# Optimization experiments

Measured on AMD Instinct MI355X. Metric: run time of the kernel, lower is better.

## Reference

```python
import jax, jax.numpy as jnp
from jax import lax

D_MODEL = 1024
BATCH = 4
SEQ = 4096
DEPTH = 2

GRID_W = 64
CTX_LEN = 256
EPS = 1e-6
ROPE_BASE = 10000.0

CONV_CH = 256
CONV_K = 31
RET_HEADS = 4
RET_DK = 64
RET_DV = 64
RET_CHUNK = 64
MLA_HEADS = 8
MLA_Q_RANK = 256
MLA_KV_RANK = 128
MLA_NOPE = 64
MLA_ROPE = 32
MLA_V = 64
D_MIX = CONV_CH + RET_HEADS * RET_DV + MLA_HEADS * MLA_V
PROJ_SIZES = (2 * CONV_CH, RET_HEADS * RET_DK, RET_HEADS * RET_DK, RET_HEADS * RET_DV, RET_HEADS * RET_DV,
              MLA_Q_RANK, MLA_KV_RANK, MLA_ROPE)
D_IN = 2 * CONV_CH + 2 * RET_HEADS * RET_DK + 2 * RET_HEADS * RET_DV + MLA_Q_RANK + MLA_KV_RANK + MLA_ROPE
D_FF = ((8 * D_MODEL // 3 + 255) // 256) * 256
ATTN_BLOCK = 128


def rmsnorm(x, g):
    xf = x.astype(jnp.float32)
    y = xf * lax.rsqrt(jnp.mean(xf * xf, axis=-1, keepdims=True) + EPS)
    return (y * g.astype(jnp.float32)).astype(x.dtype)


def layernorm(x, g, b):
    xf = x.astype(jnp.float32)
    mu = jnp.mean(xf, axis=-1, keepdims=True)
    var = jnp.mean(jnp.square(xf - mu), axis=-1, keepdims=True)
    y = (xf - mu) * lax.rsqrt(var + EPS)
    return (y * g.astype(jnp.float32) + b.astype(jnp.float32)).astype(x.dtype)


def modulate(h, shift, scale):
    return h * (1.0 + scale[:, None, :]) + shift[:, None, :]


def _rotate_half_axis(x, pos):
    f = x.shape[-1] // 2
    inv = ROPE_BASE ** (-jnp.arange(f, dtype=jnp.float32) / f)
    ang = pos.astype(jnp.float32)[:, None] * inv[None, :]
    cos = jnp.cos(ang)[None, :, None, :]
    sin = jnp.sin(ang)[None, :, None, :]
    xf = x.astype(jnp.float32)
    x1, x2 = xf[..., :f], xf[..., f:]
    return jnp.concatenate([x1 * cos - x2 * sin, x1 * sin + x2 * cos], axis=-1).astype(x.dtype)


def rope_2d(x, row, col):
    h = x.shape[-1] // 2
    return jnp.concatenate([_rotate_half_axis(x[..., :h], row), _rotate_half_axis(x[..., h:], col)], axis=-1)


def split_proj(p):
    B, T, _ = p.shape
    parts = []
    off = 0
    for s in PROJ_SIZES:
        parts.append(p[..., off:off + s])
        off += s
    a, q, k, v, g, cq, ckv, kr = parts
    q = q.reshape(B, T, RET_HEADS, RET_DK)
    k = k.reshape(B, T, RET_HEADS, RET_DK) * (RET_DK ** -0.5)
    v = v.reshape(B, T, RET_HEADS, RET_DV)
    return a, q, k, v, g, cq, ckv, kr


def conv_module(a, w_dw, b_dw, ln_g, ln_b):
    u, gt = jnp.split(a, 2, axis=-1)
    y = u * jax.nn.sigmoid(gt)
    y = lax.conv_general_dilated(y, w_dw[:, None, :], window_strides=(1,),
                                 padding=[(CONV_K // 2, CONV_K // 2)],
                                 dimension_numbers=('NWC', 'WIO', 'NWC'),
                                 feature_group_count=CONV_CH) + b_dw
    return jax.nn.silu(layernorm(y, ln_g, ln_b))


def retention_dir(q, k, v, log_g, s0, strict):
    B, T, H, DK = q.shape
    DV = v.shape[-1]
    C = RET_CHUNK
    N = T // C

    def chunks(t):
        return t.astype(jnp.float32).reshape(B, N, C, H, t.shape[-1]).transpose(1, 0, 3, 2, 4)

    qc, kc, vc = chunks(q), chunks(k), chunks(v)
    lg = log_g.astype(jnp.float32)[:, None]
    idx = jnp.arange(C, dtype=jnp.float32)
    diff = idx[:, None] - idx[None, :]
    mask = (diff > 0) if strict else (diff >= 0)
    dmat = jnp.where(mask[None], jnp.exp(lg[:, :, None] * jnp.maximum(diff, 0.0)[None]), 0.0)
    xi = jnp.exp(lg * (idx + 1.0))[:, :, None]
    zeta = jnp.exp(lg * (C - 1.0 - idx))[:, :, None]
    g_chunk = jnp.exp(lg * C)[:, :, None]

    def step(s, inp):
        qi, ki, vi = inp
        inner = jnp.einsum('bhcd,bhmd->bhcm', qi, ki) * dmat
        o = jnp.einsum('bhcm,bhmv->bhcv', inner, vi) + jnp.einsum('bhcd,bhdv->bhcv', qi, s) * xi
        s = s * g_chunk + jnp.einsum('bhmd,bhmv->bhdv', ki * zeta, vi)
        return s, o

    s, o = lax.scan(step, s0, (qc, kc, vc))
    o = o.transpose(1, 0, 3, 2, 4).reshape(B, T, H, DV)
    return o, s


def retention_bidir(q, k, v, log_g, s_fwd, s_bwd):
    o_f, sf = retention_dir(q, k, v, log_g[0], s_fwd, False)
    o_b, sb = retention_dir(q[:, ::-1], k[:, ::-1], v[:, ::-1], log_g[1], s_bwd, True)
    return o_f + o_b[:, ::-1], sf, sb


def retention_final_states(k, v, log_g):
    T = k.shape[1]
    pos = jnp.arange(T, dtype=jnp.float32)
    lg = log_g.astype(jnp.float32)
    wf = jnp.exp(lg[0][None, :] * (T - 1.0 - pos)[:, None])
    wb = jnp.exp(lg[1][None, :] * pos[:, None])
    kf = k.astype(jnp.float32)
    vf = v.astype(jnp.float32)
    sf = jnp.einsum('bthd,th,bthv->bhdv', kf, wf, vf)
    sb = jnp.einsum('bthd,th,bthv->bhdv', kf, wb, vf)
    return sf, sb


def head_groupnorm(o, g):
    B, T, H, DV = o.shape
    mu = jnp.mean(o, axis=-1, keepdims=True)
    var = jnp.mean(jnp.square(o - mu), axis=-1, keepdims=True)
    y = ((o - mu) * lax.rsqrt(var + EPS)).reshape(B, T, H * DV)
    return y * g.astype(jnp.float32)


def mla_q(cq, q_norm_g, w_uq, row, col):
    B, T, _ = cq.shape
    q = (rmsnorm(cq, q_norm_g) @ w_uq).reshape(B, T, MLA_HEADS, MLA_NOPE + MLA_ROPE)
    q_nope, q_rope = q[..., :MLA_NOPE], q[..., MLA_NOPE:]
    if row is not None:
        q_rope = rope_2d(q_rope, row, col)
    return jnp.concatenate([q_nope, q_rope], axis=-1)


def mla_kv(ckv, kr, kv_norm_g, w_ukv, row, col):
    B, T, _ = ckv.shape
    kv = (rmsnorm(ckv, kv_norm_g) @ w_ukv).reshape(B, T, MLA_HEADS, MLA_NOPE + MLA_V)
    k_nope, v = kv[..., :MLA_NOPE], kv[..., MLA_NOPE:]
    kr = kr[:, :, None, :]
    if row is not None:
        kr = rope_2d(kr, row, col)
    k = jnp.concatenate([k_nope, jnp.broadcast_to(kr, (B, T, MLA_HEADS, MLA_ROPE))], axis=-1)
    return k, v


def block_attention(q, k, v):
    B, T, H, dq = q.shape
    dv = v.shape[-1]
    nb = T // ATTN_BLOCK
    scale = dq ** -0.5
    qb = q.reshape(B, nb, ATTN_BLOCK, H, dq).transpose(1, 0, 2, 3, 4)

    def one(qi):
        s = jnp.einsum('bqhd,bkhd->bhqk', qi, k).astype(jnp.float32) * scale
        p = jax.nn.softmax(s, axis=-1).astype(v.dtype)
        return jnp.einsum('bhqk,bkhd->bqhd', p, v)

    o = lax.map(one, qb)
    return o.transpose(1, 0, 2, 3, 4).reshape(B, T, H * dv)


def mixer_out(a, o_ret, g, att, conv_w, conv_b, conv_ln_g, conv_ln_b, ret_gn_g, w_out):
    y_conv = conv_module(a, conv_w, conv_b, conv_ln_g, conv_ln_b)
    y_ret = head_groupnorm(o_ret, ret_gn_g).astype(g.dtype) * jax.nn.silu(g)
    return jnp.concatenate([y_conv, y_ret, att], axis=-1) @ w_out


def swiglu(h, w1, w2):
    u, gt = jnp.split(h @ w1, 2, axis=-1)
    return (jax.nn.silu(gt) * u) @ w2


def setup_inputs(seed: int = 0) -> dict:
    key = jax.random.key(seed)
    ks = iter(jax.random.split(key, 32))
    L = DEPTH

    def nrm(shape, scale):
        return jax.random.normal(next(ks), shape, jnp.float32) * scale

    def gain(n):
        return 1.0 + nrm((L, n), 0.02)

    base = jnp.log1p(-jnp.power(2.0, -5.0 - jnp.arange(RET_HEADS, dtype=jnp.float32)))
    return {
        "x": nrm((BATCH, SEQ, D_MODEL), 1.0),
        "c": nrm((BATCH, D_MODEL), 1.0),
        "ctx": nrm((BATCH, CTX_LEN, D_MODEL), 1.0),
        "c_ctx": nrm((D_MODEL,), 1.0),
        "mod_w": nrm((L, D_MODEL, 6 * D_MODEL), 0.5 * D_MODEL ** -0.5),
        "mod_b": nrm((L, 6 * D_MODEL), 0.02),
        "pre1_g": gain(D_MODEL),
        "post1_g": gain(D_MODEL),
        "pre2_g": gain(D_MODEL),
        "post2_g": gain(D_MODEL),
        "w_in": nrm((L, D_MODEL, D_IN), D_MODEL ** -0.5),
        "conv_w": nrm((L, CONV_K, CONV_CH), CONV_K ** -0.5),
        "conv_b": nrm((L, CONV_CH), 0.02),
        "conv_ln_g": gain(CONV_CH),
        "conv_ln_b": nrm((L, CONV_CH), 0.02),
        "ret_log_decay": base[None, None, :] * jnp.exp(nrm((L, 2, RET_HEADS), 0.1)),
        "ret_gn_g": gain(RET_HEADS * RET_DV),
        "mla_q_norm_g": gain(MLA_Q_RANK),
        "mla_w_uq": nrm((L, MLA_Q_RANK, MLA_HEADS * (MLA_NOPE + MLA_ROPE)), MLA_Q_RANK ** -0.5),
        "mla_kv_norm_g": gain(MLA_KV_RANK),
        "mla_w_ukv": nrm((L, MLA_KV_RANK, MLA_HEADS * (MLA_NOPE + MLA_V)), MLA_KV_RANK ** -0.5),
        "w_out": nrm((L, D_MIX, D_MODEL), D_MIX ** -0.5),
        "ffn_w_in": nrm((L, D_MODEL, 2 * D_FF), D_MODEL ** -0.5),
        "ffn_w_out": nrm((L, D_FF, D_MODEL), D_FF ** -0.5),
    }


def reference(x, c, ctx, c_ctx, mod_w, mod_b, pre1_g, post1_g, pre2_g, post2_g, w_in, conv_w, conv_b,
              conv_ln_g, conv_ln_b, ret_log_decay, ret_gn_g, mla_q_norm_g, mla_w_uq, mla_kv_norm_g, mla_w_ukv,
              w_out, ffn_w_in, ffn_w_out):
    B, T, _ = x.shape
    ROWS = T // GRID_W
    row = jnp.repeat(jnp.arange(ROWS, dtype=jnp.int32), GRID_W)
    col = jnp.tile(jnp.arange(GRID_W, dtype=jnp.int32), ROWS)
    xc = ctx
    for l in range(DEPTH):
        last = l == DEPTH - 1
        sh1, sc1, g1, sh2, sc2, g2 = jnp.split(jax.nn.silu(c) @ mod_w[l] + mod_b[l], 6, axis=-1)
        csh1, csc1, cg1, csh2, csc2, cg2 = jnp.split(jax.nn.silu(c_ctx)[None] @ mod_w[l] + mod_b[l], 6, axis=-1)

        pl = modulate(rmsnorm(x, pre1_g[l]), sh1, sc1) @ w_in[l]
        pc = modulate(rmsnorm(xc, pre1_g[l]), csh1, csc1) @ w_in[l]
        aL, qL, kL, vL, gL, cqL, ckvL, krL = split_proj(pl)
        aC, qC, kC, vC, gC, cqC, ckvC, krC = split_proj(pc)

        lgd = ret_log_decay[l]
        if last:
            sf, sb = retention_final_states(kC, vC, lgd)
        else:
            zeros = jnp.zeros((B, RET_HEADS, RET_DK, RET_DV), jnp.float32)
            oC_ret, sf, sb = retention_bidir(qC, kC, vC, lgd, zeros, zeros)
        oL_ret, _, _ = retention_bidir(rope_2d(qL, row, col), rope_2d(kL, row, col), vL, lgd, sf, sb)

        kmC, vmC = mla_kv(ckvC, krC, mla_kv_norm_g[l], mla_w_ukv[l], None, None)
        kmL, vmL = mla_kv(ckvL, krL, mla_kv_norm_g[l], mla_w_ukv[l], row, col)
        qmL = mla_q(cqL, mla_q_norm_g[l], mla_w_uq[l], row, col)
        attL = block_attention(qmL, jnp.concatenate([kmC, kmL], axis=1), jnp.concatenate([vmC, vmL], axis=1))

        yL = mixer_out(aL, oL_ret, gL, attL, conv_w[l], conv_b[l], conv_ln_g[l], conv_ln_b[l], ret_gn_g[l], w_out[l])
        x = x + g1[:, None, :] * rmsnorm(yL, post1_g[l])
        if not last:
            qmC = mla_q(cqC, mla_q_norm_g[l], mla_w_uq[l], None, None)
            attC = block_attention(qmC, kmC, vmC)
            yC = mixer_out(aC, oC_ret, gC, attC, conv_w[l], conv_b[l], conv_ln_g[l], conv_ln_b[l], ret_gn_g[l], w_out[l])
            xc = xc + cg1[:, None, :] * rmsnorm(yC, post1_g[l])

        hL = swiglu(modulate(rmsnorm(x, pre2_g[l]), sh2, sc2), ffn_w_in[l], ffn_w_out[l])
        x = x + g2[:, None, :] * rmsnorm(hL, post2_g[l])
        if not last:
            hC = swiglu(modulate(rmsnorm(xc, pre2_g[l]), csh2, csc2), ffn_w_in[l], ffn_w_out[l])
            xc = xc + cg2[:, None, :] * rmsnorm(hC, post2_g[l])
    return x
```

## Files before the change

### kernel.hip

```cpp
#include <hip/hip_runtime.h>
#include <hip/hip_cooperative_groups.h>
#include <stdint.h>
#include <cstdio>
namespace cg = cooperative_groups;

typedef unsigned short bf16_t;
typedef __attribute__((ext_vector_type(8))) short bf16x8;
typedef __attribute__((ext_vector_type(16))) float f32x16;
typedef __attribute__((ext_vector_type(4))) unsigned u32x4;

#define DEV __device__ __forceinline__
#define MFMA(a, b, c) __builtin_amdgcn_mfma_f32_32x32x16_bf16((a), (b), (c), 0, 0, 0)

constexpr int DM = 1024;
constexpr int NB = 4;
constexpr int SEQ = 4096;
constexpr int CTXL = 256;
constexpr int NL = NB * SEQ;
constexpr int NC = NB * CTXL;
constexpr int MR = NL + NC;
constexpr int DIN = 1952;
constexpr int PST = 2048;
constexpr int DFF = 2816;
constexpr int SKV = CTXL + SEQ;
constexpr float EPSF = 1e-6f;

constexpr size_t WT_WIN = 0;
constexpr size_t WT_WOUT = WT_WIN + (size_t)2048 * 1024 * 2;
constexpr size_t WT_FIN = WT_WOUT + (size_t)1024 * 1024 * 2;
constexpr size_t WT_FOUT = WT_FIN + (size_t)5632 * 1024 * 2;
constexpr size_t WT_UQ = WT_FOUT + (size_t)1024 * 2816 * 2;
constexpr size_t WT_UKV = WT_UQ + (size_t)1024 * 256 * 2;
constexpr size_t OFF_MODV = WT_UKV + (size_t)1024 * 128 * 2;
constexpr size_t OFF_TAB16 = OFF_MODV + (size_t)2 * 5 * 6144 * 4;
constexpr size_t OFF_TAB8 = OFF_TAB16 + (size_t)64 * 16 * 8;
constexpr size_t OFF_XC = OFF_TAB8 + (size_t)64 * 8 * 8;
constexpr size_t OFF_R1 = OFF_XC + (size_t)NC * DM * 4;
constexpr size_t OFF_P = OFF_R1;
constexpr size_t OFF_KTF = OFF_P + (size_t)MR * PST * 2;
constexpr size_t OFF_KTB = OFF_KTF + (size_t)256 * MR * 2;
constexpr size_t OFF_VRT = OFF_KTB + (size_t)256 * MR * 2;
constexpr size_t OFF_ACT = OFF_R1;
constexpr size_t R1_SIZE = (size_t)MR * DFF * 2;
constexpr size_t OFF_R2 = OFF_R1 + R1_SIZE;
constexpr size_t OFF_ST = OFF_R2;
constexpr size_t OFF_QM = OFF_ST + (size_t)2 * 4 * 4 * 68 * 4096 * 2;
constexpr size_t OFF_QC = OFF_QM + (size_t)NB * 8 * SEQ * 96 * 2;
constexpr size_t OFF_KM = OFF_QC + (size_t)NB * 8 * CTXL * 96 * 2;
constexpr size_t OFF_VT = OFF_KM + (size_t)NB * 8 * SKV * 96 * 2;
constexpr size_t R2_SIZE = (OFF_VT + (size_t)NB * 8 * 64 * SKV * 2) - OFF_R2;
constexpr size_t OFF_Y = OFF_R2;
constexpr size_t OFF_ABUF = OFF_R2 + (size_t)MR * DM * 2;
constexpr size_t OFF_UBUF = OFF_ABUF;
static_assert((size_t)2 * 4 * 4 * 68 * 4096 * 4 <= (size_t)MR * DM * 2, "UBUF");
constexpr size_t OFF_CAT = OFF_R2 + R2_SIZE;
constexpr size_t WS_TOTAL = OFF_CAT + (size_t)MR * DM * 2;
static_assert(OFF_VRT + (size_t)256 * MR * 2 <= OFF_R1 + R1_SIZE, "R1 overflow");
static_assert(OFF_ABUF + (size_t)MR * DM * 2 <= OFF_R2 + R2_SIZE, "R2 overflow");
constexpr size_t OFF_BAR = WS_TOTAL;
static_assert(OFF_BAR + 16384 <= (size_t)256 * 1024 * 1024, "ws overflow");

struct Params {
  const float *x, *c, *ctx, *c_ctx, *mod_w, *mod_b, *pre1_g, *post1_g, *pre2_g, *post2_g, *w_in, *conv_w, *conv_b,
      *conv_ln_g, *conv_ln_b, *ret_log_decay, *ret_gn_g, *mla_q_norm_g, *mla_w_uq, *mla_kv_norm_g, *mla_w_ukv, *w_out,
      *ffn_w_in, *ffn_w_out;
  float* out;
  unsigned char* ws;
  int ph_lo, ph_hi;
};

typedef __bf16 bf16v2_t __attribute__((ext_vector_type(2)));
typedef float f32v2_t __attribute__((ext_vector_type(2)));
DEV unsigned cvtpk(float lo, float hi) {
  f32v2_t v = {lo, hi};
  bf16v2_t b = __builtin_convertvector(v, bf16v2_t);
  return __builtin_bit_cast(unsigned, b);
}
DEV int otid() {
  int t;
  asm volatile("v_mov_b32 %0, %1" : "=v"(t) : "v"((int)threadIdx.x));
  return t;
}
DEV float bf2f(bf16_t u) { return __uint_as_float(((unsigned)u) << 16); }
DEV float bflo(unsigned u) { return __uint_as_float(u << 16); }
DEV float bfhi(unsigned u) { return __uint_as_float(u & 0xffff0000u); }
DEV float siluf(float x) { return x / (1.f + __expf(-x)); }
DEV float wave_sum(float v) {
  v += __shfl_xor(v, 32);
  v += __shfl_xor(v, 16);
  v += __shfl_xor(v, 8);
  v += __shfl_xor(v, 4);
  v += __shfl_xor(v, 2);
  v += __shfl_xor(v, 1);
  return v;
}
DEV int nloc(int reg, int hh) { return (reg & 3) + 8 * (reg >> 2) + 4 * hh; }
DEV void zero16(f32x16& a) {
#pragma unroll
  for (int i = 0; i < 16; i++) a[i] = 0.f;
}

DEV void gemm_main(const bf16_t* __restrict__ A, int lda, const bf16_t* __restrict__ Bt, int ldb, int nk, int m0,
                   int n0, unsigned char* smem, f32x16 (&acc)[2][2]) {
  const int tid = otid(), lane = tid & 63, w = tid >> 6;
  const int wm = w & 1, wn = w >> 1, r = lane & 31, hh = lane >> 5;
  const int lc = tid & 7, lr = tid >> 3;
  const bf16_t* ga = A + (size_t)(m0 + lr) * lda + lc * 8;
  const bf16_t* gb = Bt + (size_t)(n0 + lr) * ldb + lc * 8;
  const size_t sa32 = (size_t)32 * lda, sb32 = (size_t)32 * ldb;
  uint4 xa0, xa1, xa2, xa3, xb0, xb1, xb2, xb3;
  uint4 ya0, ya1, ya2, ya3, yb0, yb1, yb2, yb3;
#define GLOAD(P, ko)                                  \
  P##a0 = *(const uint4*)(ga + (ko));                 \
  P##a1 = *(const uint4*)(ga + sa32 + (ko));          \
  P##a2 = *(const uint4*)(ga + 2 * sa32 + (ko));      \
  P##a3 = *(const uint4*)(ga + 3 * sa32 + (ko));      \
  P##b0 = *(const uint4*)(gb + (ko));                 \
  P##b1 = *(const uint4*)(gb + sb32 + (ko));          \
  P##b2 = *(const uint4*)(gb + 2 * sb32 + (ko));      \
  P##b3 = *(const uint4*)(gb + 3 * sb32 + (ko));
#define LWRITE(P, buf)                                              \
  *(uint4*)(smem + (buf) * 16384 + wofs) = P##a0;                   \
  *(uint4*)(smem + (buf) * 16384 + wofs + 4096) = P##a1;            \
  *(uint4*)(smem + (buf) * 16384 + wofs + 8192) = P##a2;            \
  *(uint4*)(smem + (buf) * 16384 + wofs + 12288) = P##a3;           \
  *(uint4*)(smem + 32768 + (buf) * 16384 + wofs) = P##b0;           \
  *(uint4*)(smem + 32768 + (buf) * 16384 + wofs + 4096) = P##b1;    \
  *(uint4*)(smem + 32768 + (buf) * 16384 + wofs + 8192) = P##b2;    \
  *(uint4*)(smem + 32768 + (buf) * 16384 + wofs + 12288) = P##b3;
#define FRAG(s, A0, A1, B0, B1)                                   \
  {                                                               \
    const int ch = ((2 * (s) + hh) ^ rsw) << 4;                   \
    A0 = *(const bf16x8*)(cB + aoff + ch);                        \
    A1 = *(const bf16x8*)(cB + aoff + 4096 + ch);                 \
    B0 = *(const bf16x8*)(cA + boff + ch);                        \
    B1 = *(const bf16x8*)(cA + boff + 4096 + ch);                 \
  }
#define MM(A0, A1, B0, B1)                \
  acc[0][0] = MFMA(A0, B0, acc[0][0]);    \
  acc[0][1] = MFMA(A0, B1, acc[0][1]);    \
  acc[1][0] = MFMA(A1, B0, acc[1][0]);    \
  acc[1][1] = MFMA(A1, B1, acc[1][1]);
#define COMPUTE(buf)                                              \
  {                                                               \
    const unsigned char* cA = smem + (buf) * 16384;               \
    const unsigned char* cB = smem + 32768 + (buf) * 16384;       \
    bf16x8 pa0, pa1, pb0, pb1, qa0, qa1, qb0, qb1;                \
    FRAG(0, pa0, pa1, pb0, pb1)                                   \
    FRAG(1, qa0, qa1, qb0, qb1)                                   \
    MM(pa0, pa1, pb0, pb1)                                        \
    FRAG(2, pa0, pa1, pb0, pb1)                                   \
    MM(qa0, qa1, qb0, qb1)                                        \
    FRAG(3, qa0, qa1, qb0, qb1)                                   \
    MM(pa0, pa1, pb0, pb1)                                        \
    MM(qa0, qa1, qb0, qb1)                                        \
    __builtin_amdgcn_sched_group_barrier(0x100, 8, 0);            \
    __builtin_amdgcn_sched_group_barrier(0x008, 4, 0);            \
    __builtin_amdgcn_sched_group_barrier(0x100, 4, 0);            \
    __builtin_amdgcn_sched_group_barrier(0x008, 4, 0);            \
    __builtin_amdgcn_sched_group_barrier(0x100, 4, 0);            \
    __builtin_amdgcn_sched_group_barrier(0x008, 8, 0);            \
  }
  const int wofs = lr * 128 + ((lc ^ ((lr >> 1) & 7)) << 4);
  const int rsw = (r >> 1) & 7;
  const int aoff = (wn * 64 + r) * 128;
  const int boff = (wm * 64 + r) * 128;
  GLOAD(y, 0)
  GLOAD(x, 64)
  LWRITE(y, 0)
#pragma unroll
  for (int ni = 0; ni < 2; ni++)
#pragma unroll
    for (int mi = 0; mi < 2; mi++) zero16(acc[ni][mi]);
  __syncthreads();
  for (int kt = 0; kt < nk; kt += 2) {
    if (kt + 2 < nk) { GLOAD(y, (kt + 2) * 64) }
    __builtin_amdgcn_sched_barrier(0);
    COMPUTE(0)
    __builtin_amdgcn_sched_barrier(0);
    LWRITE(x, 1)
    __syncthreads();
    if (kt + 3 < nk) { GLOAD(x, (kt + 3) * 64) }
    __builtin_amdgcn_sched_barrier(0);
    COMPUTE(1)
    __builtin_amdgcn_sched_barrier(0);
    if (kt + 2 < nk) { LWRITE(y, 0) }
    __syncthreads();
  }
#undef GLOAD
#undef LWRITE
#undef COMPUTE
#undef FRAG
#undef MM
}

DEV void store4(bf16_t* dst, float a, float b, float c, float d) {
  uint2 v;
  v.x = cvtpk(a, b);
  v.y = cvtpk(c, d);
  *(uint2*)dst = v;
}

DEV void epi_plain(f32x16 (&acc)[2][2], bf16_t* C, int ldc, int m0, int n0) {
  const int lane = otid() & 63, w = otid() >> 6;
  const int wm = w & 1, wn = w >> 1, r = lane & 31, hh = lane >> 5;
#pragma unroll
  for (int ni = 0; ni < 2; ni++)
#pragma unroll
    for (int mi = 0; mi < 2; mi++) {
      const int m = m0 + wm * 64 + mi * 32 + r;
      const int nt0 = n0 + wn * 64 + ni * 32;
      bf16_t* dst = C + (size_t)m * ldc + nt0 + 4 * hh;
#pragma unroll
      for (int q = 0; q < 4; q++)
        store4(dst + 8 * q, acc[ni][mi][4 * q], acc[ni][mi][4 * q + 1], acc[ni][mi][4 * q + 2], acc[ni][mi][4 * q + 3]);
    }
}

DEV void epi_swiglu(f32x16 (&acc)[2][2], bf16_t* Act, int m0, int n0) {
  const int lane = otid() & 63, w = otid() >> 6;
  const int wm = w & 1, wn = w >> 1, r = lane & 31, hh = lane >> 5;
#pragma unroll
  for (int mi = 0; mi < 2; mi++) {
    const int m = m0 + wm * 64 + mi * 32 + r;
    bf16_t* dst = Act + (size_t)m * DFF + ((n0 + wn * 64) >> 1) + 4 * hh;
#pragma unroll
    for (int q = 0; q < 4; q++) {
      float o[4];
#pragma unroll
      for (int e = 0; e < 4; e++) o[e] = siluf(acc[1][mi][4 * q + e]) * acc[0][mi][4 * q + e];
      store4(dst + 8 * q, o[0], o[1], o[2], o[3]);
    }
  }
}

DEV void epi_win(const Params& p, int l, f32x16 (&acc)[2][2], int m0, int n0) {
  const int lane = otid() & 63, w = otid() >> 6;
  const int wm = w & 1, wn = w >> 1, r = lane & 31, hh = lane >> 5;
  bf16_t* P = (bf16_t*)(p.ws + OFF_P);
  bf16_t* KTF = (bf16_t*)(p.ws + OFF_KTF);
  bf16_t* KTB = (bf16_t*)(p.ws + OFF_KTB);
  bf16_t* VRT = (bf16_t*)(p.ws + OFF_VRT);
  const float2* tab16 = (const float2*)(p.ws + OFF_TAB16);
  const float2* tab8 = (const float2*)(p.ws + OFF_TAB8);
  const float* lgd = p.ret_log_decay + l * 8;
#pragma unroll
  for (int ni = 0; ni < 2; ni++)
#pragma unroll
    for (int mi = 0; mi < 2; mi++) {
      const int nt0 = n0 + wn * 64 + ni * 32;
      if (nt0 >= DIN) continue;
      const int m = m0 + wm * 64 + mi * 32 + r;
      const bool lat = m < NL;
      const int t = m & 4095;
      f32x16 v = acc[ni][mi];
      bool storeP = true;
      if (nt0 >= 512 && nt0 < 1024) {
        if (lat) {
          const int pos = ((nt0 >> 5) & 1) ? (t & 63) : (t >> 6);
#pragma unroll
          for (int rg = 0; rg < 8; rg++) {
            const int i = (rg & 3) + 8 * (rg >> 2) + 4 * hh;
            const float2 cs = tab16[pos * 16 + i];
            const float x1 = v[rg], x2 = v[rg + 8];
            v[rg] = x1 * cs.x - x2 * cs.y;
            v[rg + 8] = x1 * cs.y + x2 * cs.x;
          }
        }
        if (nt0 >= 768) {
#pragma unroll
          for (int i = 0; i < 16; i++) v[i] *= 0.125f;
          const int hk = (nt0 - 768) >> 6;
          const float lf = lgd[hk], lb = lgd[4 + hk];
          const int j = m & 63;
          const float wf = __expf(lf * (float)(63 - j)), wb = __expf(lb * (float)j);
          const int dk0 = nt0 - 768;
#pragma unroll
          for (int rg = 0; rg < 16; rg += 2) {
            const unsigned uf = cvtpk(v[rg] * wf, v[rg + 1] * wf);
            const unsigned ub = cvtpk(v[rg] * wb, v[rg + 1] * wb);
            const size_t o0 = (size_t)(dk0 + nloc(rg, hh)) * MR + m;
            KTF[o0] = (bf16_t)(uf & 0xffff);
            KTF[o0 + MR] = (bf16_t)(uf >> 16);
            KTB[o0] = (bf16_t)(ub & 0xffff);
            KTB[o0 + MR] = (bf16_t)(ub >> 16);
          }
        }
      } else if (nt0 >= 1024 && nt0 < 1280) {
        storeP = false;
        const int dv0 = nt0 - 1024;
#pragma unroll
        for (int rg = 0; rg < 16; rg += 2) {
          const unsigned u = cvtpk(v[rg], v[rg + 1]);
          const size_t o0 = (size_t)(dv0 + nloc(rg, hh)) * MR + m;
          VRT[o0] = (bf16_t)(u & 0xffff);
          VRT[o0 + MR] = (bf16_t)(u >> 16);
        }
      } else if (nt0 == 1920) {
        if (lat) {
#pragma unroll
          for (int g = 0; g < 2; g++) {
            const int pos = g ? (t & 63) : (t >> 6);
#pragma unroll
            for (int e = 0; e < 4; e++) {
              const int rg = 8 * g + e;
              const float2 cs = tab8[pos * 8 + e + 4 * hh];
              const float x1 = v[rg], x2 = v[rg + 4];
              v[rg] = x1 * cs.x - x2 * cs.y;
              v[rg + 4] = x1 * cs.y + x2 * cs.x;
            }
          }
        }
      }
      if (storeP) {
        bf16_t* dst = P + (size_t)m * PST + nt0 + 4 * hh;
#pragma unroll
        for (int q = 0; q < 4; q++) store4(dst + 8 * q, v[4 * q], v[4 * q + 1], v[4 * q + 2], v[4 * q + 3]);
      }
    }
}

DEV void row_scales(const bf16_t* A, int lda, int K, int m0, unsigned char* smem, float& rs0, float& rs1) {
  const int tid = otid(), lane = tid & 63, w = tid >> 6;
  const int wm = w & 1, r = lane & 31;
  const int row = tid >> 1, half = tid & 1;
  const uint4* ptr = (const uint4*)(A + (size_t)(m0 + row) * lda + half * (K / 2));
  float ss = 0.f;
  for (int i = 0; i < K / 16; i++) {
    const uint4 u = ptr[i];
    float a;
    a = bflo(u.x); ss += a * a; a = bfhi(u.x); ss += a * a;
    a = bflo(u.y); ss += a * a; a = bfhi(u.y); ss += a * a;
    a = bflo(u.z); ss += a * a; a = bfhi(u.z); ss += a * a;
    a = bflo(u.w); ss += a * a; a = bfhi(u.w); ss += a * a;
  }
  ss += __shfl_xor(ss, 1);
  float* sf = (float*)smem;
  if (half == 0) sf[row] = rsqrtf(ss / (float)K + EPSF);
  __syncthreads();
  rs0 = sf[wm * 64 + r];
  rs1 = sf[wm * 64 + 32 + r];
  __syncthreads();
}

DEV void mla_q_tile(const Params& p, int mt, int nt, unsigned char* smem) {
  const int lane = otid() & 63, w = otid() >> 6;
  const int wm = w & 1, wn = w >> 1, r = lane & 31, hh = lane >> 5;
  const bf16_t* P = (const bf16_t*)(p.ws + OFF_P);
  const int m0 = mt * 128, n0 = nt * 128;
  float rs[2];
  row_scales(P + 1536, PST, 256, m0, smem, rs[0], rs[1]);
  f32x16 acc[2][2];
  gemm_main(P + 1536, PST, (const bf16_t*)(p.ws + WT_UQ), 256, 4, m0, n0, smem, acc);
  const float2* tab8 = (const float2*)(p.ws + OFF_TAB8);
  bf16_t* QM = (bf16_t*)(p.ws + OFF_QM);
  bf16_t* QC = (bf16_t*)(p.ws + OFF_QC);
  const float qscale = 0.10206207261596575f * 1.4426950408889634f;
#pragma unroll
  for (int ni = 0; ni < 2; ni++)
#pragma unroll
    for (int mi = 0; mi < 2; mi++) {
      const int hq = nt, off = wn * 64 + ni * 32;
      if (off >= 96) continue;
      const int m = m0 + wm * 64 + mi * 32 + r;
      const bool lat = m < NL;
      const int t = m & 4095;
      f32x16 v = acc[ni][mi];
      const float sc = rs[mi] * qscale;
#pragma unroll
      for (int i = 0; i < 16; i++) v[i] *= sc;
      if (off == 64 && lat) {
#pragma unroll
        for (int g = 0; g < 2; g++) {
          const int pos = g ? (t & 63) : (t >> 6);
#pragma unroll
          for (int e = 0; e < 4; e++) {
            const int rg = 8 * g + e;
            const float2 cs = tab8[pos * 8 + e + 4 * hh];
            const float x1 = v[rg], x2 = v[rg + 4];
            v[rg] = x1 * cs.x - x2 * cs.y;
            v[rg + 4] = x1 * cs.y + x2 * cs.x;
          }
        }
      }
      bf16_t* dst;
      if (lat) {
        const int b = m >> 12;
        dst = QM + ((size_t)(b * 8 + hq) * SEQ + t) * 96 + off + 4 * hh;
      } else {
        const int mc = m - NL;
        const int b = mc >> 8, s = mc & 255;
        dst = QC + ((size_t)(b * 8 + hq) * CTXL + s) * 96 + off + 4 * hh;
      }
#pragma unroll
      for (int q = 0; q < 4; q++) store4(dst + 8 * q, v[4 * q], v[4 * q + 1], v[4 * q + 2], v[4 * q + 3]);
    }
}

DEV void mla_kv_tile(const Params& p, int mt, int nt, unsigned char* smem) {
  const int tid = otid(), lane = tid & 63, w = tid >> 6;
  const int wm = w & 1, wn = w >> 1, r = lane & 31, hh = lane >> 5;
  const bf16_t* P = (const bf16_t*)(p.ws + OFF_P);
  bf16_t* KM = (bf16_t*)(p.ws + OFF_KM);
  bf16_t* VT = (bf16_t*)(p.ws + OFF_VT);
  const int m0 = mt * 128, n0 = nt * 128;
  const int hk = nt;
  {
    const int row = tid >> 1, half = tid & 1;
    const int m = m0 + row;
    int b, spos;
    if (m < NL) { b = m >> 12; spos = CTXL + (m & 4095); } else { const int mc = m - NL; b = mc >> 8; spos = mc & 255; }
    const uint4* src = (const uint4*)(P + (size_t)m * PST + 1920 + half * 16);
    uint4* dst = (uint4*)(KM + ((size_t)(b * 8 + hk) * SKV + spos) * 96 + 64 + half * 16);
    const uint4 a = src[0], c = src[1];
    dst[0] = a;
    dst[1] = c;
  }
  float rs[2];
  row_scales(P + 1792, PST, 128, m0, smem, rs[0], rs[1]);
  f32x16 acc[2][2];
  gemm_main(P + 1792, PST, (const bf16_t*)(p.ws + WT_UKV), 128, 2, m0, n0, smem, acc);
#pragma unroll
  for (int ni = 0; ni < 2; ni++)
#pragma unroll
    for (int mi = 0; mi < 2; mi++) {
      const int m = m0 + wm * 64 + mi * 32 + r;
      int b, spos;
      if (m < NL) { b = m >> 12; spos = CTXL + (m & 4095); } else { const int mc = m - NL; b = mc >> 8; spos = mc & 255; }
      f32x16 v = acc[ni][mi];
#pragma unroll
      for (int i = 0; i < 16; i++) v[i] *= rs[mi];
      if (wn == 0) {
        bf16_t* dst = KM + ((size_t)(b * 8 + hk) * SKV + spos) * 96 + ni * 32 + 4 * hh;
#pragma unroll
        for (int q = 0; q < 4; q++) store4(dst + 8 * q, v[4 * q], v[4 * q + 1], v[4 * q + 2], v[4 * q + 3]);
      } else {
        bf16_t* dst = VT + ((size_t)(b * 8 + hk) * 64 + ni * 32) * SKV + spos;
#pragma unroll
        for (int rg = 0; rg < 16; rg += 2) {
          const unsigned u = cvtpk(v[rg], v[rg + 1]);
          const size_t o0 = (size_t)nloc(rg, hh) * SKV;
          dst[o0] = (bf16_t)(u & 0xffff);
          dst[o0 + SKV] = (bf16_t)(u >> 16);
        }
      }
    }
}

template <int QT>
DEV void attn_task(const Params& p, int b, int hq, int q0, bool isctx, int nkeys, unsigned char* smem) {
  const int tid = otid(), lane = tid & 63, w = tid >> 6;
  const int r = lane & 31, hh = lane >> 5;
  const bf16_t* Qb = isctx ? (const bf16_t*)(p.ws + OFF_QC) + (size_t)(b * 8 + hq) * CTXL * 96
                           : (const bf16_t*)(p.ws + OFF_QM) + (size_t)(b * 8 + hq) * SEQ * 96;
  const bf16_t* Kb = (const bf16_t*)(p.ws + OFF_KM) + (size_t)(b * 8 + hq) * SKV * 96;
  const bf16_t* Vb = (const bf16_t*)(p.ws + OFF_VT) + (size_t)(b * 8 + hq) * 64 * SKV;
  bf16_t* CAT = (bf16_t*)(p.ws + OFF_CAT);
  const int qw0 = q0 + w * (32 * QT);
  bf16x8 qf[QT][6];
#pragma unroll
  for (int qt = 0; qt < QT; qt++)
#pragma unroll
    for (int s = 0; s < 6; s++) qf[qt][s] = *(const bf16x8*)(Qb + (size_t)(qw0 + qt * 32 + r) * 96 + 16 * s + 8 * hh);
  f32x16 O[2][QT];
  float mrow[QT], lrow[QT];
#pragma unroll
  for (int qt = 0; qt < QT; qt++) {
    zero16(O[0][qt]);
    zero16(O[1][qt]);
    mrow[qt] = -1e30f;
    lrow[qt] = 0.f;
  }
  const int vdv0 = tid >> 3, vc = tid & 7;
  const int kap = (r & 0x13) | ((r & 4) << 1) | ((r & 8) >> 1);
  const int ntiles = nkeys >> 6;
  uint4 rk0, rk1, rk2, rv0, rv1;
  const bf16_t* vg0 = Vb + (size_t)vdv0 * SKV + vc * 8;
  const bf16_t* vg1 = Vb + (size_t)(vdv0 + 32) * SKV + vc * 8;
  {
    const uint4* kg = (const uint4*)(Kb);
    rk0 = kg[tid];
    rk1 = kg[tid + 256];
    rk2 = kg[tid + 512];
    rv0 = *(const uint4*)(vg0);
    rv1 = *(const uint4*)(vg1);
  }
  int kwo0, kwo1, kwo2;
  {
    int ci = tid, key = ci / 12, c = ci - key * 12;
    kwo0 = key * 208 + c * 16;
    ci = tid + 256; key = ci / 12; c = ci - key * 12;
    kwo1 = key * 208 + c * 16;
    ci = tid + 512; key = ci / 12; c = ci - key * 12;
    kwo2 = key * 208 + c * 16;
  }
  const int vwo = vdv0 * 128 + ((vc ^ ((vdv0 >> 1) & 7)) << 4);
  *(uint4*)(smem + kwo0) = rk0;
  *(uint4*)(smem + kwo1) = rk1;
  *(uint4*)(smem + kwo2) = rk2;
  *(uint4*)(smem + 13312 + vwo) = rv0;
  *(uint4*)(smem + 13312 + vwo + 4096) = rv1;
  __syncthreads();
  const int rsw = (r >> 1) & 7;
  for (int kt = 0; kt < ntiles; kt++) {
    const int cur = kt & 1;
    if (kt + 1 < ntiles) {
      const uint4* kg = (const uint4*)(Kb + (size_t)(kt + 1) * 64 * 96);
      rk0 = kg[tid];
      rk1 = kg[tid + 256];
      rk2 = kg[tid + 512];
      rv0 = *(const uint4*)(vg0 + (kt + 1) * 64);
      rv1 = *(const uint4*)(vg1 + (kt + 1) * 64);
    }
    const unsigned char* Kl = smem + cur * 21504;
    const unsigned char* Vl = Kl + 13312;
    f32x16 S[2][QT];
#pragma unroll
    for (int qt = 0; qt < QT; qt++) {
      zero16(S[0][qt]);
      zero16(S[1][qt]);
    }
#pragma unroll
    for (int s = 0; s < 6; s++) {
      const bf16x8 k0 = *(const bf16x8*)(Kl + kap * 208 + (2 * s + hh) * 16);
      const bf16x8 k1 = *(const bf16x8*)(Kl + (32 + kap) * 208 + (2 * s + hh) * 16);
#pragma unroll
      for (int qt = 0; qt < QT; qt++) {
        S[0][qt] = MFMA(k0, qf[qt][s], S[0][qt]);
        S[1][qt] = MFMA(k1, qf[qt][s], S[1][qt]);
      }
    }
    bf16x8 pf[QT][4];
#pragma unroll
    for (int qt = 0; qt < QT; qt++) {
      float mx = S[0][qt][0];
#pragma unroll
      for (int i = 1; i < 16; i++) mx = fmaxf(mx, S[0][qt][i]);
#pragma unroll
      for (int i = 0; i < 16; i++) mx = fmaxf(mx, S[1][qt][i]);
      mx = fmaxf(mx, __shfl_xor(mx, 32));
      if (__any(mx > mrow[qt] + 8.f)) {
        const float mnew = fmaxf(mrow[qt], mx);
        const float alpha = __builtin_amdgcn_exp2f(mrow[qt] - mnew);
        mrow[qt] = mnew;
        lrow[qt] *= alpha;
#pragma unroll
        for (int i = 0; i < 16; i++) {
          O[0][qt][i] *= alpha;
          O[1][qt][i] *= alpha;
        }
      }
      const float mcur = mrow[qt];
      float sum = 0.f;
#pragma unroll
      for (int mt = 0; mt < 2; mt++)
#pragma unroll
        for (int i = 0; i < 16; i++) {
          const float pv = __builtin_amdgcn_exp2f(S[mt][qt][i] - mcur);
          S[mt][qt][i] = pv;
          sum += pv;
        }
      lrow[qt] += sum;
#pragma unroll
      for (int ks = 0; ks < 4; ks++) {
        const int mt = ks >> 1, o = 8 * (ks & 1);
        u32x4 u;
        u.x = cvtpk(S[mt][qt][o + 0], S[mt][qt][o + 1]);
        u.y = cvtpk(S[mt][qt][o + 2], S[mt][qt][o + 3]);
        u.z = cvtpk(S[mt][qt][o + 4], S[mt][qt][o + 5]);
        u.w = cvtpk(S[mt][qt][o + 6], S[mt][qt][o + 7]);
        pf[qt][ks] = __builtin_bit_cast(bf16x8, u);
      }
    }
#pragma unroll
    for (int ks = 0; ks < 4; ks++) {
      const int ch = ((2 * ks + hh) ^ rsw) << 4;
      const bf16x8 v0 = *(const bf16x8*)(Vl + r * 128 + ch);
      const bf16x8 v1 = *(const bf16x8*)(Vl + (32 + r) * 128 + ch);
#pragma unroll
      for (int qt = 0; qt < QT; qt++) {
        O[0][qt] = MFMA(v0, pf[qt][ks], O[0][qt]);
        O[1][qt] = MFMA(v1, pf[qt][ks], O[1][qt]);
      }
    }
    if (kt + 1 < ntiles) {
      unsigned char* nb = smem + (cur ^ 1) * 21504;
      *(uint4*)(nb + kwo0) = rk0;
      *(uint4*)(nb + kwo1) = rk1;
      *(uint4*)(nb + kwo2) = rk2;
      *(uint4*)(nb + 13312 + vwo) = rv0;
      *(uint4*)(nb + 13312 + vwo + 4096) = rv1;
    }
    __syncthreads();
  }
#pragma unroll
  for (int qt = 0; qt < QT; qt++) {
    const float lt = lrow[qt] + __shfl_xor(lrow[qt], 32);
    const float inv = 1.f / lt;
    const int qi = qw0 + qt * 32 + r;
    const int m = isctx ? (NL + b * CTXL + qi) : (b * SEQ + qi);
#pragma unroll
    for (int dvt = 0; dvt < 2; dvt++) {
      bf16_t* dst = CAT + (size_t)m * DM + 512 + hq * 64 + dvt * 32 + 4 * hh;
#pragma unroll
      for (int q = 0; q < 4; q++)
        store4(dst + 8 * q, O[dvt][qt][4 * q] * inv, O[dvt][qt][4 * q + 1] * inv, O[dvt][qt][4 * q + 2] * inv,
               O[dvt][qt][4 * q + 3] * inv);
    }
  }
}

DEV int chunk_rowbase(int b, int cidx) { return cidx < 4 ? NL + b * CTXL + cidx * 64 : b * SEQ + (cidx - 4) * 64; }

DEV void ret_local_task(const Params& p, int b, int cidx, int h) {
  const int lane = otid() & 63, w = otid() >> 6;
  const int r = lane & 31, hh = lane >> 5;
  const int dvh = w & 1, dkh = w >> 1;
  const int rowbase = chunk_rowbase(b, cidx);
  const bf16_t* VRT = (const bf16_t*)(p.ws + OFF_VRT);
  const bf16_t* KTF = (const bf16_t*)(p.ws + OFF_KTF);
  const bf16_t* KTB = (const bf16_t*)(p.ws + OFF_KTB);
  float* UB = (float*)(p.ws + OFF_UBUF);
  const bf16_t* arow = VRT + (size_t)(h * 64 + dvh * 32 + r) * MR + rowbase + 8 * hh;
  const size_t boff = (size_t)(h * 64 + dkh * 32 + r) * MR + rowbase + 8 * hh;
  bf16x8 va[4], kf[4], kb[4];
#pragma unroll
  for (int s = 0; s < 4; s++) {
    va[s] = *(const bf16x8*)(arow + 16 * s);
    kf[s] = *(const bf16x8*)(KTF + boff + 16 * s);
    kb[s] = *(const bf16x8*)(KTB + boff + 16 * s);
  }
  f32x16 uf, ub;
  zero16(uf);
  zero16(ub);
#pragma unroll
  for (int s = 0; s < 4; s++) {
    uf = MFMA(va[s], kf[s], uf);
    ub = MFMA(va[s], kb[s], ub);
  }
#pragma unroll
  for (int dir = 0; dir < 2; dir++) {
    float* Up = UB + ((((size_t)dir * 4 + b) * 4 + h) * 68 + cidx) * 4096 + (dvh * 32) * 64 + dkh * 32 + r;
#pragma unroll
    for (int rg = 0; rg < 16; rg++) Up[nloc(rg, hh) * 64] = dir == 0 ? uf[rg] : ub[rg];
  }
}

DEV void ret_scan_elem(const Params& p, int l) {
  const int gid = blockIdx.x * 256 + otid();
  const float* UB = (const float*)(p.ws + OFF_UBUF);
  bf16_t* ST = (bf16_t*)(p.ws + OFF_ST);
  for (int idx = gid; idx < 32 * 4096; idx += gridDim.x * 256) {
    const int e = idx & 4095, dbh = idx >> 12;
    const int dir = dbh >> 4, h = dbh & 3;
    const float g64 = __expf(p.ret_log_decay[l * 8 + dir * 4 + h] * 64.f);
    const float* Up = UB + (size_t)dbh * 68 * 4096 + e;
    bf16_t* Sp = ST + (size_t)dbh * 68 * 4096 + e;
    float S = 0.f;
    if (dir == 0) {
#pragma unroll 17
      for (int c = 0; c < 68; c++) {
        Sp[(size_t)c * 4096] = (bf16_t)(cvtpk(S, S) & 0xffff);
        S = S * g64 + Up[(size_t)c * 4096];
      }
    } else {
#pragma unroll
// ... 363 lines not shown
      const float ang = (float)pos * inv;
      tab8[ii] = make_float2(__cosf(ang), __sinf(ang));
    }
  }
}


#define XB_TMO      128
#define XB_XCNT(j)  (256  + 64 * (j))
#define XB_XSUB(j)  (1280 + 64 * (j))
#define XB_XGEN(j)  (2304 + 64 * (j))
#define XB_TOP      3328
#define XB_TOPGEN   3392
#define XCD_BAR_WORDS 3456
#define XB_SPIN_CAP (1u << 20)
DEV unsigned xb_ld(unsigned* p) { return __hip_atomic_load(p, __ATOMIC_RELAXED, __HIP_MEMORY_SCOPE_AGENT); }
DEV unsigned xb_add(unsigned* p, unsigned v) { return __hip_atomic_fetch_add(p, v, __ATOMIC_RELAXED, __HIP_MEMORY_SCOPE_AGENT); }
DEV unsigned xb_xcc_id() { return (unsigned)__builtin_amdgcn_s_getreg((3 << 11) | 20) & 0xFu; }
#define XB_SPIN(cond, bar) do { unsigned _sp = 0; while (cond) { __builtin_amdgcn_s_sleep(1); \
    if ((++_sp & 255u) == 0u) { if (xb_ld(&(bar)[XB_TMO])) break; if (_sp > XB_SPIN_CAP) { atomicAdd(&(bar)[XB_TMO], 1u); break; } } } } while (0)
struct XcdBarrier { unsigned* bar; unsigned x; unsigned nloc, nx; };
DEV void xcd_barrier_complete(unsigned* bar, unsigned x, unsigned& nloc, unsigned& nx) {
  const unsigned G = gridDim.x * gridDim.y * gridDim.z;
  unsigned sum, cnt, mine, sp = 0u;
  for (;;) {
    sum = 0u; cnt = 0u; mine = 0u;
#pragma unroll
    for (unsigned j = 0; j < 16; ++j) { const unsigned c = xb_ld(&bar[XB_XCNT(j)]); sum += c; cnt += (c > 0u) ? 1u : 0u; mine = (j == x) ? c : mine; }
    if (sum == G) break;
    __builtin_amdgcn_s_sleep(1);
    if ((++sp & 255u) == 0u) { if (xb_ld(&bar[XB_TMO])) break; if (sp > XB_SPIN_CAP) { atomicAdd(&bar[XB_TMO], 1u); break; } }
  }
  nloc = mine > 0u ? mine : 1u; nx = cnt > 0u ? cnt : 1u;
}
DEV void xcd_barrier(XcdBarrier& b) {
  asm volatile("s_waitcnt vmcnt(0)" ::: "memory");
  __syncthreads();
  if (otid() == 0) {
    unsigned* bar = b.bar;
    __builtin_amdgcn_s_waitcnt(0);
    if (b.nloc == 0u) xcd_barrier_complete(bar, b.x, b.nloc, b.nx);
    const unsigned nloc = b.nloc, nx = b.nx;
    const unsigned old = xb_add(&bar[XB_XSUB(b.x)], 1u);
    const unsigned gen = old / nloc;
    if (old + 1u == (gen + 1u) * nloc) {
      __builtin_amdgcn_fence(__ATOMIC_RELEASE, "agent");
      asm volatile("s_waitcnt vmcnt(0)" ::: "memory");
      const unsigned og = xb_add(&bar[XB_TOP], 1u);
      const unsigned tg = og / nx;
      if (og + 1u == (tg + 1u) * nx) xb_add(&bar[XB_TOPGEN], 1u);
      else XB_SPIN(xb_ld(&bar[XB_TOPGEN]) == tg, bar);
      __builtin_amdgcn_fence(__ATOMIC_ACQUIRE, "agent");
      xb_add(&bar[XB_XGEN(b.x)], 1u);
      asm volatile("s_waitcnt vmcnt(0)" ::: "memory");
    } else {
      XB_SPIN(xb_ld(&bar[XB_XGEN(b.x)]) == gen, bar);
      __builtin_amdgcn_fence(__ATOMIC_ACQUIRE, "agent");
      asm volatile("s_waitcnt vmcnt(0)" ::: "memory");
    }
  }
  b.nloc = __builtin_amdgcn_readfirstlane(b.nloc);
  b.nx = __builtin_amdgcn_readfirstlane(b.nx);
  __syncthreads();
}

constexpr int ATT_QT = 1;
constexpr int ATT_QB = 128 * ATT_QT;

DEV void run_phase(const Params& pin, int ph, unsigned char* smem) {
  Params p = pin;
  {
    size_t zoff;
    asm volatile("s_mov_b64 %0, 0" : "=s"(zoff));
    p.ws = pin.ws + zoff;
  }
  const int bid = blockIdx.x, nb = gridDim.x;
  float* modv = (float*)(p.ws + OFF_MODV);
  float* XC = (float*)(p.ws + OFF_XC);
  bf16_t* ABUF = (bf16_t*)(p.ws + OFF_ABUF);
  bf16_t* YB = (bf16_t*)(p.ws + OFF_Y);
  if (ph == 0) {
    const int total = WC_TOTAL + 192 + 1;
    for (int t = bid; t < total; t += nb) {
      if (t < 192) mod_task(p, t, smem);
      else if (t == 192) tab_task(p);
      else wconv_dispatch(p, 0, t - 193, smem);
    }
    return;
  }
  if (ph == 1) {
    row_phase(p, MR, p.x, p.ctx, nullptr, nullptr, nullptr, 0, nullptr, nullptr, p.pre1_g, modv, 0, 1, ABUF);
    return;
  }
  const int l = (ph - 2) / 10;
  int k = (ph - 2) % 10;
  if (k == 2) { ret_scan_elem(p, l); return; }
  if (k > 2) k -= 1;
  const bool last = (l == 1);
  const int MT_ALL = MR / 128, MT_ACT = last ? NL / 128 : MR / 128;
  switch (k) {
    case 0: {
      const int total = MT_ALL * 16;
      for (int t = bid; t < total; t += nb) {
        const int mt = t % MT_ALL, nt = t / MT_ALL;
        f32x16 acc[2][2];
        gemm_main(ABUF, DM, (const bf16_t*)(p.ws + WT_WIN), DM, 16, mt * 128, nt * 128, smem, acc);
        epi_win(p, l, acc, mt * 128, nt * 128);
      }
    } break;
    case 1: {
      const int nconv = (last ? NL : MR) / 32;
      const int nloc_t = 4 * 68 * 4;
      const int total = nloc_t + nconv;
      for (int t = bid; t < total; t += nb) {
        if (t < nloc_t) ret_local_task(p, (t >> 2) & 3, t >> 4, t & 3);
        else conv_task(p, l, t - nloc_t, smem);
      }
    } break;
    case 2: {
      const int nq = MT_ACT * 8, nkv = MT_ALL * 8;
      const int nret = (last ? 64 : 68) * 4 * 2;
      const int total = nq + nkv + nret;
      for (int t = bid; t < total; t += nb) {
        if (t < nq) mla_q_tile(p, t % MT_ACT, t / MT_ACT, smem);
        else if (t < nq + nkv) { const int u = t - nq; mla_kv_tile(p, u % MT_ALL, u / MT_ALL, smem); }
        else {
          const int u = t - nq - nkv;
          const int hp = u & 1, bb = (u >> 1) & 3, cc = u >> 3;
          ret_out_task(p, l, bb, last ? cc + 4 : cc, hp);
        }
      }
    } break;
    case 3: {
      const int nlat = 32 * (SEQ / ATT_QB);
      const int nctx = last ? 0 : 32 * (CTXL / ATT_QB);
      const int total = nlat + nctx;
      for (int t = bid; t < total; t += nb) {
        if (t < nlat) {
          const int bh = t % 32, qb = t / 32;
          attn_task<ATT_QT>(p, bh >> 3, bh & 7, qb * ATT_QB, false, SKV, smem);
        } else {
          const int u = t - nlat;
          const int bh = u % 32, qb = u / 32;
          attn_task<ATT_QT>(p, bh >> 3, bh & 7, qb * ATT_QB, true, CTXL, smem);
        }
      }
    } break;
    case 4: {
      const int total = MT_ACT * 8;
      for (int t = bid; t < total; t += nb) {
        const int mt = t % MT_ACT, nt = t / MT_ACT;
        f32x16 acc[2][2];
        gemm_main((const bf16_t*)(p.ws + OFF_CAT), DM, (const bf16_t*)(p.ws + WT_WOUT), DM, 16, mt * 128, nt * 128, smem, acc);
        epi_plain(acc, YB, DM, mt * 128, nt * 128);
      }
    } break;
    case 5: {
      const float* ml = modv + (size_t)l * 5 * 6144;
      row_phase(p, last ? NL : MR, l == 0 ? p.x : p.out, l == 0 ? p.ctx : XC, YB, p.post1_g + l * DM, ml, 2, p.out, XC,
                p.pre2_g + l * DM, ml, 3, 4, ABUF);
    } break;
    case 6: {
      const int total = MT_ACT * 44;
      for (int t = bid; t < total; t += nb) {
        const int mt = t % MT_ACT, nt = t / MT_ACT;
        f32x16 acc[2][2];
        gemm_main(ABUF, DM, (const bf16_t*)(p.ws + WT_FIN), DM, 16, mt * 128, nt * 128, smem, acc);
        epi_swiglu(acc, (bf16_t*)(p.ws + OFF_ACT), mt * 128, nt * 128);
      }
    } break;
    case 7: {
      const int total = MT_ACT * 8;
      for (int t = bid; t < total; t += nb) {
        const int mt = t % MT_ACT, nt = t / MT_ACT;
        f32x16 acc[2][2];
        gemm_main((const bf16_t*)(p.ws + OFF_ACT), DFF, (const bf16_t*)(p.ws + WT_FOUT), DFF, 44, mt * 128, nt * 128, smem, acc);
        epi_plain(acc, YB, DM, mt * 128, nt * 128);
      }
    } break;
    case 8: {
      const float* ml = modv + (size_t)l * 5 * 6144;
      if (!last) {
        for (int t = bid; t < WC_TOTAL; t += nb) wconv_dispatch(p, 1, t, smem);
        const float* mn = modv + (size_t)(l + 1) * 5 * 6144;
        row_phase(p, MR, p.out, XC, YB, p.post2_g + l * DM, ml, 5, p.out, XC, p.pre1_g + (l + 1) * DM, mn, 0, 1, ABUF);
      } else {
        row_phase(p, NL, p.out, XC, YB, p.post2_g + l * DM, ml, 5, p.out, XC, nullptr, nullptr, 0, 0, nullptr);
      }
    } break;
  }
}

__global__ void __launch_bounds__(256, 2) mega_kernel(Params p) {
  __shared__ __attribute__((aligned(16))) unsigned char smem[65536];
  XcdBarrier xb;
  xb.bar = (unsigned*)(p.ws + OFF_BAR);
  xb.x = xb_xcc_id();
  xb.nloc = 0u;
  xb.nx = 0u;
  if (threadIdx.x == 0) (void)xb_add(&xb.bar[XB_XCNT(xb.x)], 1u);
  for (int ph = p.ph_lo; ph < p.ph_hi; ph++) {
    run_phase(p, ph, smem);
    if (ph + 1 < p.ph_hi) xcd_barrier(xb);
  }
}

extern "C" void kernel_launch(void* const* d_in, const int* in_sizes, int n_in, void* d_out, int out_size, void* d_ws,
                              size_t ws_size, hipStream_t stream) {
  static int grid_blocks = 0;
  if (!grid_blocks) {
    int dev = 0, cus = 0, per_cu = 0;
    hipGetDevice(&dev);
    hipDeviceGetAttribute(&cus, hipDeviceAttributeMultiprocessorCount, dev);
    hipOccupancyMaxActiveBlocksPerMultiprocessor(&per_cu, mega_kernel, 256, 0);
    if (per_cu > 2) per_cu = 2;
    if (per_cu < 1) per_cu = 1;
    grid_blocks = cus * per_cu;
  }
  Params p{};
  const float** pp = (const float**)&p;
  for (int i = 0; i < 24; i++) pp[i] = (const float*)d_in[i];
  p.out = (float*)d_out;
  p.ws = (unsigned char*)d_ws;
#ifndef SPLIT_LAUNCH
#define SPLIT_LAUNCH 0
#endif
#if SPLIT_LAUNCH
  for (int ph = 0; ph < 22; ph++) {
    p.ph_lo = ph;
    p.ph_hi = ph + 1;
    void* args[] = {&p};
    hipError_t e = hipLaunchCooperativeKernel((void*)mega_kernel, dim3(grid_blocks), dim3(256), args, 0, stream);
    if (e != hipSuccess) fprintf(stderr, "cooperative launch failed: %s (grid %d)\n", hipGetErrorString(e), grid_blocks);
  }
#else
  p.ph_lo = 0;
  p.ph_hi = 22;
  hipMemsetAsync((unsigned char*)d_ws + OFF_BAR, 0, XCD_BAR_WORDS * 4, stream);
  void* args[] = {&p};
  hipError_t e = hipLaunchCooperativeKernel((void*)mega_kernel, dim3(grid_blocks), dim3(256), args, 0, stream);
  if (e != hipSuccess) fprintf(stderr, "cooperative launch failed: %s (grid %d)\n", hipGetErrorString(e), grid_blocks);
#endif
}

__global__ void __launch_bounds__(256, 2) regalloc_anchor_kernel(Params p) {
  __shared__ __attribute__((aligned(16))) unsigned char smem[65536];
  attn_task<ATT_QT>(p, blockIdx.x, blockIdx.y, 0, false, SKV, smem);
}
```

Before: 2.409 ms.

## Stage GEMM epilogues through LDS for coalesced stores, raise MFMA priority

The plain and SwiGLU GEMM epilogues now write converted bf16 results into shared memory and then store full 16-byte coalesced rows to global memory, replacing the scattered 8-byte per-lane stores. The GEMM main loop raises wave priority around the MFMA compute blocks, and the attention task pins the Q fragments in registers and adds a scheduling barrier after its prefetch loads. The epilogue change adds two block barriers and LDS traffic per output tile, which may cost more than it saves on the smaller GEMMs.

```diff
diff --git a/kernel.hip b/kernel.hip
--- a/kernel.hip
+++ b/kernel.hip
@@ -176,13 +176,17 @@
   for (int kt = 0; kt < nk; kt += 2) {
     if (kt + 2 < nk) { GLOAD(y, (kt + 2) * 64) }
     __builtin_amdgcn_sched_barrier(0);
+    __builtin_amdgcn_s_setprio(1);
     COMPUTE(0)
+    __builtin_amdgcn_s_setprio(0);
     __builtin_amdgcn_sched_barrier(0);
     LWRITE(x, 1)
     __syncthreads();
     if (kt + 3 < nk) { GLOAD(x, (kt + 3) * 64) }
     __builtin_amdgcn_sched_barrier(0);
+    __builtin_amdgcn_s_setprio(1);
     COMPUTE(1)
+    __builtin_amdgcn_s_setprio(0);
     __builtin_amdgcn_sched_barrier(0);
     if (kt + 2 < nk) { LWRITE(y, 0) }
     __syncthreads();
@@ -201,37 +205,59 @@
   *(uint2*)dst = v;
 }
 
-DEV void epi_plain(f32x16 (&acc)[2][2], bf16_t* C, int ldc, int m0, int n0) {
-  const int lane = otid() & 63, w = otid() >> 6;
+DEV void epi_plain(f32x16 (&acc)[2][2], bf16_t* C, int ldc, int m0, int n0, unsigned char* smem) {
+  const int tid = otid(), lane = tid & 63, w = tid >> 6;
   const int wm = w & 1, wn = w >> 1, r = lane & 31, hh = lane >> 5;
 #pragma unroll
   for (int ni = 0; ni < 2; ni++)
 #pragma unroll
     for (int mi = 0; mi < 2; mi++) {
-      const int m = m0 + wm * 64 + mi * 32 + r;
-      const int nt0 = n0 + wn * 64 + ni * 32;
-      bf16_t* dst = C + (size_t)m * ldc + nt0 + 4 * hh;
-#pragma unroll
-      for (int q = 0; q < 4; q++)
-        store4(dst + 8 * q, acc[ni][mi][4 * q], acc[ni][mi][4 * q + 1], acc[ni][mi][4 * q + 2], acc[ni][mi][4 * q + 3]);
-    }
-}
-
-DEV void epi_swiglu(f32x16 (&acc)[2][2], bf16_t* Act, int m0, int n0) {
-  const int lane = otid() & 63, w = otid() >> 6;
+      unsigned char* dst = smem + (wm * 64 + mi * 32 + r) * 272 + (wn * 64 + ni * 32 + 4 * hh) * 2;
+#pragma unroll
+      for (int q = 0; q < 4; q++) {
+        uint2 v;
+        v.x = cvtpk(acc[ni][mi][4 * q], acc[ni][mi][4 * q + 1]);
+        v.y = cvtpk(acc[ni][mi][4 * q + 2], acc[ni][mi][4 * q + 3]);
+        *(uint2*)(dst + 16 * q) = v;
+      }
+    }
+  __syncthreads();
+#pragma unroll
+  for (int i = 0; i < 8; i++) {
+    const int idx = tid + 256 * i;
+    const int row = idx >> 4, ch = idx & 15;
+    const uint4 v = *(const uint4*)(smem + row * 272 + ch * 16);
+    *(uint4*)(C + (size_t)(m0 + row) * ldc + n0 + ch * 8) = v;
+  }
+  __syncthreads();
+}
+
+DEV void epi_swiglu(f32x16 (&acc)[2][2], bf16_t* Act, int m0, int n0, unsigned char* smem) {
+  const int tid = otid(), lane = tid & 63, w = tid >> 6;
   const int wm = w & 1, wn = w >> 1, r = lane & 31, hh = lane >> 5;
 #pragma unroll
   for (int mi = 0; mi < 2; mi++) {
-    const int m = m0 + wm * 64 + mi * 32 + r;
-    bf16_t* dst = Act + (size_t)m * DFF + ((n0 + wn * 64) >> 1) + 4 * hh;
+    unsigned char* dst = smem + (wm * 64 + mi * 32 + r) * 144 + (wn * 32 + 4 * hh) * 2;
 #pragma unroll
     for (int q = 0; q < 4; q++) {
       float o[4];
 #pragma unroll
       for (int e = 0; e < 4; e++) o[e] = siluf(acc[1][mi][4 * q + e]) * acc[0][mi][4 * q + e];
-      store4(dst + 8 * q, o[0], o[1], o[2], o[3]);
-    }
-  }
+      uint2 v;
+      v.x = cvtpk(o[0], o[1]);
+      v.y = cvtpk(o[2], o[3]);
+      *(uint2*)(dst + 16 * q) = v;
+    }
+  }
+  __syncthreads();
+#pragma unroll
+  for (int i = 0; i < 4; i++) {
+    const int idx = tid + 256 * i;
+    const int row = idx >> 3, ch = idx & 7;
+    const uint4 v = *(const uint4*)(smem + row * 144 + ch * 16);
+    *(uint4*)(Act + (size_t)(m0 + row) * DFF + (n0 >> 1) + ch * 8) = v;
+  }
+  __syncthreads();
 }
 
 DEV void epi_win(const Params& p, int l, f32x16 (&acc)[2][2], int m0, int n0) {
@@ -500,6 +526,10 @@
   *(uint4*)(smem + kwo2) = rk2;
   *(uint4*)(smem + 13312 + vwo) = rv0;
   *(uint4*)(smem + 13312 + vwo + 4096) = rv1;
+#pragma unroll
+  for (int qt = 0; qt < QT; qt++)
+#pragma unroll
+    for (int s = 0; s < 6; s++) asm volatile("" ::"v"(qf[qt][s]));
   __syncthreads();
   const int rsw = (r >> 1) & 7;
   for (int kt = 0; kt < ntiles; kt++) {
@@ -512,6 +542,7 @@
       rv0 = *(const uint4*)(vg0 + (kt + 1) * 64);
       rv1 = *(const uint4*)(vg1 + (kt + 1) * 64);
     }
+    __builtin_amdgcn_sched_barrier(0);
     const unsigned char* Kl = smem + cur * 21504;
     const unsigned char* Vl = Kl + 13312;
     f32x16 S[2][QT];
@@ -1181,7 +1212,7 @@
         const int mt = t % MT_ACT, nt = t / MT_ACT;
         f32x16 acc[2][2];
         gemm_main((const bf16_t*)(p.ws + OFF_CAT), DM, (const bf16_t*)(p.ws + WT_WOUT), DM, 16, mt * 128, nt * 128, smem, acc);
-        epi_plain(acc, YB, DM, mt * 128, nt * 128);
+        epi_plain(acc, YB, DM, mt * 128, nt * 128, smem);
       }
     } break;
     case 5: {
@@ -1195,7 +1226,7 @@
         const int mt = t % MT_ACT, nt = t / MT_ACT;
         f32x16 acc[2][2];
         gemm_main(ABUF, DM, (const bf16_t*)(p.ws + WT_FIN), DM, 16, mt * 128, nt * 128, smem, acc);
-        epi_swiglu(acc, (bf16_t*)(p.ws + OFF_ACT), mt * 128, nt * 128);
+        epi_swiglu(acc, (bf16_t*)(p.ws + OFF_ACT), mt * 128, nt * 128, smem);
       }
     } break;
     case 7: {
@@ -1204,7 +1235,7 @@
         const int mt = t % MT_ACT, nt = t / MT_ACT;
         f32x16 acc[2][2];
         gemm_main((const bf16_t*)(p.ws + OFF_ACT), DFF, (const bf16_t*)(p.ws + WT_FOUT), DFF, 44, mt * 128, nt * 128, smem, acc);
-        epi_plain(acc, YB, DM, mt * 128, nt * 128);
+        epi_plain(acc, YB, DM, mt * 128, nt * 128, smem);
       }
     } break;
     case 8: {
```

Result: faster. 2.334 ms (-3.1%).
